# Kernel tuning notes

Hardware: AMD Instinct MI355X
Metric: run time of the kernel (lower is better)

Reference implementation:

```python
"""Hybrid bidirectional encoder trunk, two layers, applied to two request groups with shared weights.

Layer i uses token mixer (i mod 2): 0 = windowed grouped-query attention (+-128 tokens, ALiBi, per-head sink logit),
1 = 2-D neighbourhood attention over a GRID_W-wide token grid with a learned 2-D relative position bias.
In every layer 4 memory cross-attention heads run in parallel with the mixer heads (one combined input
projection, one output projection). Each layer is followed by a gated ConvFFN. Pre-RMSNorm, plain residuals,
final RMSNorm.

Inputs : x_prompt (BATCH, SEQ, D_MODEL), x_sample (DEC_BATCH, DEC_SEQ, D_MODEL),
         mem_prompt (BATCH, MEM_LEN, D_MODEL), mem_sample (DEC_BATCH, MEM_LEN, D_MODEL), weights.
Outputs: (y_prompt (BATCH, SEQ, D_MODEL), y_sample (DEC_BATCH, DEC_SEQ, D_MODEL)).
"""
import jax, jax.numpy as jnp
from jax import lax
import numpy as np

D_MODEL = 1024
BATCH = 32
SEQ = 2048
DEPTH = 2
DEC_BATCH = 1
DEC_SEQ = 16384

HEAD_DIM = 64
N_Q_HEADS = 12
N_KV_HEADS_A = 4
N_MEM_HEADS = 4
MEM_LEN = 256
WINDOW = 128
BLOCK = 128
GRID_W = 64
NA_ROWS_MAX = 8
NA_COLS = 16
D_FF = 2816
CONV_W = 3
EPS = 1e-6
NEG = -1e30
N_LAYERS_A = (DEPTH + 1) // 2
N_LAYERS_B = DEPTH // 2
Q_WIDTH = N_Q_HEADS * HEAD_DIM
KV_WIDTH_A = N_KV_HEADS_A * HEAD_DIM
MEM_WIDTH = N_MEM_HEADS * HEAD_DIM
IN_WIDTH_A = Q_WIDTH + 2 * KV_WIDTH_A + MEM_WIDTH
IN_WIDTH_B = 3 * Q_WIDTH + MEM_WIDTH
MIX_WIDTH = Q_WIDTH + MEM_WIDTH
RPB_ROWS = 2 * NA_ROWS_MAX - 1
RPB_COLS = 2 * NA_COLS - 1


def rms_norm(x, g):
    xf = x.astype(jnp.float32)
    y = xf * lax.rsqrt(jnp.mean(xf * xf, axis=-1, keepdims=True) + EPS)
    return (y * g.astype(jnp.float32)).astype(x.dtype)


def alibi_slopes(n):
    return jnp.asarray((2.0 ** (-8.0 * np.arange(1, n + 1, dtype=np.float32) / n)).astype(np.float32))


def window_gqa(q, k, v, sink):
    """q (B,T,Hq,d), k/v (B,T,Hkv,d), sink (Hq,) -> (B,T,Hq*d). Each query sees |t-s| <= WINDOW."""
    B, T, Hq, d = q.shape
    Hkv = k.shape[2]
    rep = Hq // Hkv
    nb = T // BLOCK
    kb_len = BLOCK + 2 * WINDOW
    kp = jnp.pad(k, ((0, 0), (WINDOW, WINDOW), (0, 0), (0, 0)))
    vp = jnp.pad(v, ((0, 0), (WINDOW, WINDOW), (0, 0), (0, 0)))
    qg = q.reshape(B, T, Hkv, rep, d)
    rel = jnp.arange(BLOCK)[:, None] - jnp.arange(kb_len)[None, :] + WINDOW
    in_window = jnp.abs(rel) <= WINDOW
    alibi = -alibi_slopes(Hq).reshape(Hkv, rep, 1, 1) * jnp.abs(rel).astype(jnp.float32)
    sink_f = sink.astype(jnp.float32).reshape(Hkv, rep, 1)
    scale = HEAD_DIM ** -0.5

    def one_block(j):
        start = j * BLOCK
        qb = lax.dynamic_slice_in_dim(qg, start, BLOCK, axis=1).astype(jnp.float32)
        kb = lax.dynamic_slice_in_dim(kp, start, kb_len, axis=1).astype(jnp.float32)
        vb = lax.dynamic_slice_in_dim(vp, start, kb_len, axis=1).astype(jnp.float32)
        s_pos = start - WINDOW + jnp.arange(kb_len)
        valid = in_window & ((s_pos >= 0) & (s_pos < T))[None, :]
        sc = jnp.einsum('bqgrd,bkgd->bgrqk', qb, kb) * scale + alibi
        sc = jnp.where(valid, sc, NEG)
        m = jnp.maximum(sc.max(axis=-1), sink_f)
        p = jnp.exp(sc - m[..., None])
        denom = p.sum(axis=-1) + jnp.exp(sink_f - m)
        o = jnp.einsum('bgrqk,bkgd->bqgrd', p, vb)
        o = o / jnp.transpose(denom, (0, 3, 1, 2))[..., None]
        return o.astype(q.dtype)

    out = lax.map(one_block, jnp.arange(nb))
    return jnp.moveaxis(out, 0, 1).reshape(B, T, Hq * d)


def neighbourhood_attn(q, k, v, rpb):
    """q/k/v (B,T,H,d), rpb (H,RPB_ROWS,RPB_COLS) -> (B,T,H*d). Token t sits at (t//GRID_W, t%GRID_W)."""
    B, T, H, d = q.shape
    rows = T // GRID_W
    kr = min(NA_ROWS_MAX, rows)
    qg = q.reshape(B, rows, GRID_W, H, d)
    kg = k.reshape(B, rows, GRID_W, H, d)
    vg = v.reshape(B, rows, GRID_W, H, d)
    cols = np.arange(GRID_W)
    c0 = np.clip(cols - NA_COLS // 2, 0, GRID_W - NA_COLS)
    col_idx = c0[:, None] + np.arange(NA_COLS)[None, :]
    dc = col_idx - cols[:, None]
    bias_cols = rpb.astype(jnp.float32)[:, :, dc + NA_COLS - 1]
    scale = HEAD_DIM ** -0.5

    def one_row(r):
        r0 = jnp.clip(r - kr // 2, 0, rows - kr)
        qr = lax.dynamic_index_in_dim(qg, r, axis=1, keepdims=False).astype(jnp.float32)
        kw = lax.dynamic_slice_in_dim(kg, r0, kr, axis=1)
        vw = lax.dynamic_slice_in_dim(vg, r0, kr, axis=1)
        kq = kw[:, :, col_idx].astype(jnp.float32)
        vq = vw[:, :, col_idx].astype(jnp.float32)
        dr = r0 + jnp.arange(kr) - r + NA_ROWS_MAX - 1
        bias = jnp.transpose(bias_cols[:, dr], (0, 2, 1, 3))
        sc = jnp.einsum('bchd,bicjhd->bhcij', qr, kq) * scale + bias[None]
        p = jax.nn.softmax(sc.reshape(B, H, GRID_W, kr * NA_COLS), axis=-1)
        p = p.reshape(B, H, GRID_W, kr, NA_COLS)
        o = jnp.einsum('bhcij,bicjhd->bchd', p, vq)
        return o.astype(q.dtype)

    out = lax.map(one_row, jnp.arange(rows))
    return jnp.moveaxis(out, 0, 1).reshape(B, T, H * d)


def memory_attn(qm, mem_n, w_mem_kv):
    """qm (B,T,Hm,d), mem_n (B,MEM_LEN,D) -> (B,T,Hm*d). Dense attention over the memory tokens."""
    B, T, Hm, d = qm.shape
    kv = mem_n @ w_mem_kv
    km, vm = jnp.split(kv, 2, axis=-1)
    km = km.reshape(B, -1, Hm, d).astype(jnp.float32)
    vm = vm.reshape(B, -1, Hm, d).astype(jnp.float32)
    sc = jnp.einsum('bthd,bmhd->bhtm', qm.astype(jnp.float32), km) * (HEAD_DIM ** -0.5)
    p = jax.nn.softmax(sc, axis=-1)
    o = jnp.einsum('bhtm,bmhd->bthd', p, vm)
    return o.reshape(B, T, Hm * d).astype(qm.dtype)


def conv_ffn(h, w_gate, w_up, conv_w, conv_b, w_down):
    """Gated MLP with a centred depthwise convolution (width CONV_W) on the gate branch before SiLU."""
    T = h.shape[1]
    g = h @ w_gate
    pad = CONV_W // 2
    gp = jnp.pad(g, ((0, 0), (pad, pad), (0, 0)))
    g = sum(gp[:, tap:tap + T] * conv_w[tap] for tap in range(CONV_W)) + conv_b
    return (jax.nn.silu(g) * (h @ w_up)) @ w_down


def trunk(x, mem, g_mix, g_mem, w_in_a, sink_a, w_in_b, rpb_b, w_mem_kv, w_o,
          g_ffn, w_gate, w_up, conv_w, conv_b, w_down, g_final):
    B, T, _ = x.shape
    for i in range(DEPTH):
        h = rms_norm(x, g_mix[i])
        mem_n = rms_norm(mem, g_mem[i])
        j = i // 2
        if i % 2 == 0:
            proj = h @ w_in_a[j]
            q, k, v, qm = jnp.split(proj, [Q_WIDTH, Q_WIDTH + KV_WIDTH_A, Q_WIDTH + 2 * KV_WIDTH_A], axis=-1)
            o_mix = window_gqa(q.reshape(B, T, N_Q_HEADS, HEAD_DIM),
                               k.reshape(B, T, N_KV_HEADS_A, HEAD_DIM),
                               v.reshape(B, T, N_KV_HEADS_A, HEAD_DIM), sink_a[j])
        else:
            proj = h @ w_in_b[j]
            q, k, v, qm = jnp.split(proj, [Q_WIDTH, 2 * Q_WIDTH, 3 * Q_WIDTH], axis=-1)
            o_mix = neighbourhood_attn(q.reshape(B, T, N_Q_HEADS, HEAD_DIM),
                                       k.reshape(B, T, N_Q_HEADS, HEAD_DIM),
                                       v.reshape(B, T, N_Q_HEADS, HEAD_DIM), rpb_b[j])
        o_mem = memory_attn(qm.reshape(B, T, N_MEM_HEADS, HEAD_DIM), mem_n, w_mem_kv[i])
        x = x + jnp.concatenate([o_mix, o_mem], axis=-1) @ w_o[i]
        h = rms_norm(x, g_ffn[i])
        x = x + conv_ffn(h, w_gate[i], w_up[i], conv_w[i], conv_b[i], w_down[i])
    return rms_norm(x, g_final)


def setup_inputs(seed: int = 0) -> dict:
    key = jax.random.key(seed)
    ks = jax.random.split(key, 20)
    f32 = jnp.float32

    def nrm(k, shape, scale):
        return jax.random.normal(k, shape, f32) * scale

    return {
        "x_prompt": nrm(ks[0], (BATCH, SEQ, D_MODEL), 1.0),
        "x_sample": nrm(ks[1], (DEC_BATCH, DEC_SEQ, D_MODEL), 1.0),
        "mem_prompt": nrm(ks[2], (BATCH, MEM_LEN, D_MODEL), 1.0),
        "mem_sample": nrm(ks[3], (DEC_BATCH, MEM_LEN, D_MODEL), 1.0),
        "g_mix": 1.0 + nrm(ks[4], (DEPTH, D_MODEL), 0.02),
        "g_mem": 1.0 + nrm(ks[5], (DEPTH, D_MODEL), 0.02),
        "w_in_a": nrm(ks[6], (N_LAYERS_A, D_MODEL, IN_WIDTH_A), D_MODEL ** -0.5),
        "sink_a": nrm(ks[7], (N_LAYERS_A, N_Q_HEADS), 0.5),
        "w_in_b": nrm(ks[8], (N_LAYERS_B, D_MODEL, IN_WIDTH_B), D_MODEL ** -0.5),
        "rpb_b": nrm(ks[9], (N_LAYERS_B, N_Q_HEADS, RPB_ROWS, RPB_COLS), 0.1),
        "w_mem_kv": nrm(ks[10], (DEPTH, D_MODEL, 2 * MEM_WIDTH), D_MODEL ** -0.5),
        "w_o": nrm(ks[11], (DEPTH, MIX_WIDTH, D_MODEL), MIX_WIDTH ** -0.5),
        "g_ffn": 1.0 + nrm(ks[12], (DEPTH, D_MODEL), 0.02),
        "w_gate": nrm(ks[13], (DEPTH, D_MODEL, D_FF), D_MODEL ** -0.5),
        "w_up": nrm(ks[14], (DEPTH, D_MODEL, D_FF), D_MODEL ** -0.5),
        "conv_w": nrm(ks[15], (DEPTH, CONV_W, D_FF), CONV_W ** -0.5),
        "conv_b": nrm(ks[16], (DEPTH, D_FF), 0.01),
        "w_down": nrm(ks[17], (DEPTH, D_FF, D_MODEL), D_FF ** -0.5),
        "g_final": 1.0 + nrm(ks[18], (D_MODEL,), 0.02),
    }


def reference(x_prompt, x_sample, mem_prompt, mem_sample, g_mix, g_mem, w_in_a, sink_a, w_in_b, rpb_b,
              w_mem_kv, w_o, g_ffn, w_gate, w_up, conv_w, conv_b, w_down, g_final):
    y_prompt = trunk(x_prompt, mem_prompt, g_mix, g_mem, w_in_a, sink_a, w_in_b, rpb_b, w_mem_kv, w_o,
                     g_ffn, w_gate, w_up, conv_w, conv_b, w_down, g_final)
    y_sample = trunk(x_sample, mem_sample, g_mix, g_mem, w_in_a, sink_a, w_in_b, rpb_b, w_mem_kv, w_o,
                     g_ffn, w_gate, w_up, conv_w, conv_b, w_down, g_final)
    return (y_prompt, y_sample)
```

## Files before the change

kernel.hip:

```cpp
#include <hip/hip_runtime.h>
#include <hip/hip_cooperative_groups.h>
#include <cstdio>
#include <cstdint>
namespace cg = cooperative_groups;

#ifndef PROBE_REP
#define PROBE_REP 0
#endif
#define NREP(k) (((PROBE_REP >> (k)) & 1) ? 2 : 1)
#ifndef MK_ONE_LAUNCH
#define MK_ONE_LAUNCH 1
#endif

namespace pg8 {
#define PG8_LAS __attribute__((address_space(3)))
typedef unsigned short bf16_t;
typedef short bf16x8 __attribute__((ext_vector_type(8)));
typedef float f32x4 __attribute__((ext_vector_type(4)));
typedef unsigned u32x4 __attribute__((ext_vector_type(4)));
typedef unsigned u32x2 __attribute__((ext_vector_type(2)));
constexpr int BM = 256, BK = 64, HALF = 128, HTB = HALF * BK * 2, STAGE_BYTES = 8 * HTB, NXCD = 8, WGM = 8;

__host__ __device__ __forceinline__ int lds_byte(int r, int c) { const int st = (r >> 4) * 2 + (c >> 5), rr = r & 15, cc = c & 31, ob = rr * 64 + cc * 2; return st * 1024 + (ob ^ (((ob >> 9) & 1) << 5)); }
__host__ __device__ __forceinline__ void stage_rc(int b, int& R, int& C) { const int st = b / 1024, sb = b % 1024, swz = sb ^ (((sb >> 9) & 1) << 5); R = (st >> 1) * 16 + swz / 64; C = (st & 1) * 32 + (swz % 64) / 2; }
// ... 294 lines not shown
            PG8_WAIT_L(8); PG8_BAR; PG8_WAIT_L(0); PG8_MMA(0, 0, At, B0); PG8_BAR; PG8_SCHED;
            PG8_LDB(B1, 0, 1); PG8_STAGE(PG8_SB(0, 0), b2, voffB);
            PG8_BAR; PG8_WAIT_L(0); PG8_MMA(0, 1, At, B1); PG8_BAR;
            PG8_LDA(At, 0, 1); PG8_STAGE(PG8_SA(0, 0), a2, voffA);
            PG8_BAR; PG8_WAIT_L(0); PG8_MMA(1, 0, At, B0); PG8_BAR; PG8_SCHED;
            PG8_STAGE(PG8_SB(0, 1), b2 + hstepB, voffB);
            PG8_WAIT_V(6); PG8_BAR; PG8_MMA(1, 1, At, B1); PG8_BAR;
            PG8_LDB(B0, 1, 0); PG8_SCHED; PG8_LDA(At, 1, 0); PG8_STAGE(PG8_SA(0, 1), a2 + hstepA, voffA);
            PG8_WAIT_L(8); PG8_BAR; PG8_WAIT_L(0); PG8_MMA(0, 0, At, B0); PG8_BAR; PG8_SCHED;
            PG8_LDB(B1, 1, 1); PG8_STAGE(PG8_SB(1, 0), b3, voffB);
            PG8_BAR; PG8_WAIT_L(0); PG8_MMA(0, 1, At, B1); PG8_BAR;
            PG8_LDA(At, 1, 1); PG8_STAGE(PG8_SA(1, 0), a3, voffA);
            PG8_BAR; PG8_WAIT_L(0); PG8_MMA(1, 0, At, B0); PG8_BAR; PG8_SCHED;
            PG8_STAGE(PG8_SB(1, 1), b3 + hstepB, voffB);
            PG8_WAIT_V(6); PG8_BAR; PG8_MMA(1, 1, At, B1); PG8_BAR;
            }
        }
        if constexpr (ALIGN_EPI) { if (wr == 0) PG8_BAR; }
        E(acc, cur, wr, wc, fr, fq);
        if (!has_next) break;
#pragma unroll
        for (int a = 0; a < 2; ++a)
#pragma unroll
            for (int b = 0; b < 2; ++b)
#pragma unroll
                for (int m = 0; m < 4; ++m)
#pragma unroll
                    for (int n = 0; n < 2; ++n) acc[a][b][m][n] = (f32x4){0.f, 0.f, 0.f, 0.f};
        cur = nxt; cA = nA; cB = nB; ++ui;
        if constexpr (ALIGN_EPI) { if (wr == 1) PG8_BAR; }
    }
    PG8_WAIT_V(0);
    if constexpr (!ALIGN_EPI) { if (wr == 0) PG8_BAR; }
    PG8_BAR;
#undef PG8_SA
#undef PG8_SB
#undef PG8_STAGE
#undef PG8_LDA
#undef PG8_LDB
#undef PG8_MMA
#undef PG8_WAIT_V
#undef PG8_WAIT_L
#undef PG8_BAR
#undef PG8_SCHED
}
}

#define LAS __attribute__((address_space(3)))
#define CAS __attribute__((address_space(4)))
typedef unsigned short bf16;
typedef float f32x4 __attribute__((ext_vector_type(4)));
typedef float f32x16 __attribute__((ext_vector_type(16)));
typedef short bf16x8 __attribute__((ext_vector_type(8)));
typedef short s16x4 __attribute__((ext_vector_type(4)));
typedef unsigned u32x4 __attribute__((ext_vector_type(4)));
typedef unsigned u32x2 __attribute__((ext_vector_type(2)));

constexpr int D = 1024, MTOK = 81920, MPROMPT = 65536, MMEM = 8448, FF = 2816;
constexpr int NTILE = MTOK / 256;
constexpr size_t MiB = 1u << 20;
constexpr size_t WS_CTL = 0, CTL_ZERO_BYTES = 131072;
constexpr int CW_PANEL = 4096;
constexpr size_t WS_XS = 110 * MiB + 768 * 1024;
constexpr size_t WS_WINA = 1 * MiB, WS_WINB = 4 * MiB, WS_WMKV = 9 * MiB, WS_WO = 11 * MiB, WS_WGU = 15 * MiB, WS_WD = 37 * MiB;
constexpr size_t WS_SS = 49 * MiB, WS_SSM = 55 * MiB, WS_MB = 56 * MiB, WS_MKV = 73 * MiB, WS_SB = 90 * MiB;
constexpr size_t WS_XB = 112 * MiB, WS_PROJ = 272 * MiB, WS_O = 672 * MiB, WS_ACT = 272 * MiB, WS_END = 832 * MiB;
static_assert(WS_WINA + (size_t)1536 * 1024 * 2 <= WS_WINB && WS_WINB + (size_t)2560 * 1024 * 2 <= WS_WMKV && WS_WMKV + (size_t)1024 * 1024 * 2 <= WS_WO && WS_WO + (size_t)2 * 1024 * 1024 * 2 <= WS_WGU &&
              WS_WGU + (size_t)2 * 5632 * 1024 * 2 <= WS_WD && WS_WD + (size_t)2 * 1024 * 2816 * 2 <= WS_SS && WS_SS + (size_t)MTOK * 16 <= WS_SSM && WS_SSM + (size_t)MMEM * 16 <= WS_MB &&
              WS_MB + (size_t)MMEM * 1024 * 2 <= WS_MKV && WS_MKV + (size_t)MMEM * 1024 * 2 <= WS_SB && WS_SB + (size_t)NTILE * 6 * FF * 4 <= WS_XB && WS_XB + (size_t)MTOK * 1024 * 2 <= WS_PROJ &&
              WS_PROJ + (size_t)MTOK * 2560 * 2 <= WS_O && WS_O + (size_t)MTOK * 1024 * 2 <= WS_END && WS_ACT + (size_t)MTOK * FF * 2 <= WS_END, "d_ws map");

static_assert((CW_PANEL + 64 * 320) * 4 <= (int)CTL_ZERO_BYTES && WS_SB + (size_t)NTILE * 6 * FF * 4 <= WS_XS && WS_XS + (size_t)320 * 4 * 256 * 4 <= WS_XB, "ctl / exchange map");
constexpr int LDS_X_OFF = 131072;
constexpr int MISC_OFF = 131072 + 2 * 17 * 128 * 4 + 512;
constexpr int LDS_BYTES = 131072 + 2 * 17 * 128 * 4 + 1024;
constexpr int NWAVES = 8;

__device__ __forceinline__ unsigned f2bf(float f) { unsigned u = __builtin_bit_cast(unsigned, f); return (u + 0x7fffu + ((u >> 16) & 1u)) >> 16; }
__device__ __forceinline__ unsigned pk2(float lo, float hi) { return f2bf(lo) | (f2bf(hi) << 16); }
__device__ __forceinline__ float wave_sum(float v) {
#pragma unroll
    for (int o = 1; o < 64; o <<= 1) v += __shfl_xor(v, o);
    return v;
}

#define XB_TMO      128
#define XB_XCNT(j)  (256  + 64 * (j))
#define XB_XSUB(j)  (1280 + 64 * (j))
#define XB_XGEN(j)  (2304 + 64 * (j))
#define XB_TOP      3328
#define XB_TOPGEN   3392
#define XCD_BAR_WORDS 3456
#define XB_SPIN_CAP (1u << 22)
__device__ __forceinline__ unsigned xb_ld(unsigned* p)              { return __hip_atomic_load(p, __ATOMIC_RELAXED, __HIP_MEMORY_SCOPE_AGENT); }
__device__ __forceinline__ unsigned xb_add(unsigned* p, unsigned v) { return __hip_atomic_fetch_add(p, v, __ATOMIC_RELAXED, __HIP_MEMORY_SCOPE_AGENT); }
__device__ __forceinline__ unsigned xb_xcc_id() { return (unsigned)__builtin_amdgcn_s_getreg((3 << 11) | 20) & 0xFu; }
#define XB_SPIN(cond, bar) do { unsigned _sp = 0; while (cond) { __builtin_amdgcn_s_sleep(1); \
    if ((++_sp & 255u) == 0u) { if (xb_ld(&(bar)[XB_TMO])) break; if (_sp > XB_SPIN_CAP) { atomicAdd(&(bar)[XB_TMO], 1u); break; } } } } while (0)
__device__ __forceinline__ void xcd_barrier_complete(unsigned* bar, unsigned x, unsigned& nloc, unsigned& nx) {
    const unsigned G = gridDim.x * gridDim.y * gridDim.z;
    unsigned sum, cnt, mine, sp = 0u;
    for (;;) {
        sum = 0u; cnt = 0u; mine = 0u;
#pragma unroll
        for (unsigned j = 0; j < 16; ++j) { const unsigned c = xb_ld(&bar[XB_XCNT(j)]); sum += c; cnt += (c > 0u) ? 1u : 0u; mine = (j == x) ? c : mine; }
        if (sum == G) break;
        __builtin_amdgcn_s_sleep(1);
        if ((++sp & 255u) == 0u) { if (xb_ld(&bar[XB_TMO])) break; if (sp > XB_SPIN_CAP) { atomicAdd(&bar[XB_TMO], 1u); break; } }
    }
    nloc = mine > 0u ? mine : 1u; nx = cnt > 0u ? cnt : 1u;
}
__device__ __forceinline__ void xcd_barrier(unsigned* bar, volatile __attribute__((address_space(3))) unsigned* st) {
    asm volatile("s_waitcnt vmcnt(0)" ::: "memory");
    __syncthreads();
    if (threadIdx.x == 0) {
        const unsigned x = xb_xcc_id();
        __builtin_amdgcn_s_waitcnt(0);
        unsigned nloc = st[0], nx = st[1];
        if (nloc == 0u) { xcd_barrier_complete(bar, x, nloc, nx); st[0] = nloc; st[1] = nx; }
        const unsigned old = xb_add(&bar[XB_XSUB(x)], 1u);
        const unsigned gen = old / nloc;
        if (old + 1u == (gen + 1u) * nloc) {
            __builtin_amdgcn_fence(__ATOMIC_RELEASE, "agent");
            asm volatile("s_waitcnt vmcnt(0)" ::: "memory");
            const unsigned og = xb_add(&bar[XB_TOP], 1u);
            const unsigned tg = og / nx;
            if (og + 1u == (tg + 1u) * nx) xb_add(&bar[XB_TOPGEN], 1u);
            else XB_SPIN(xb_ld(&bar[XB_TOPGEN]) == tg, bar);
            __builtin_amdgcn_fence(__ATOMIC_ACQUIRE, "agent");
            xb_add(&bar[XB_XGEN(x)], 1u);
            asm volatile("s_waitcnt vmcnt(0)" ::: "memory");
        } else {
            XB_SPIN(xb_ld(&bar[XB_XGEN(x)]) == gen, bar);
            __builtin_amdgcn_fence(__ATOMIC_ACQUIRE, "agent");
            asm volatile("s_waitcnt vmcnt(0)" ::: "memory");
        }
    }
    __syncthreads();
}

__device__ __forceinline__ void p0_transpose_item(const float* W, int K, int N, bf16* WT, int row_off, int mode, const float* gain, LAS float* scr, int item, int lane) {
    const int nblk = N / 32, kb = item / nblk, nb = item % nblk, k0 = 64 * kb, n0 = 32 * nb;
#pragma unroll 8
    for (int i = 0; i < 32; ++i) { const int kk = 2 * i + (lane >> 5); float v = W[(size_t)(k0 + kk) * N + n0 + (lane & 31)]; if (gain) v *= gain[k0 + kk]; scr[kk * 33 + (lane & 31)] = v; }
    asm volatile("s_waitcnt lgkmcnt(0)" ::: "memory");
    const int c = lane & 7;
    const int drow0 = (mode == 0) ? row_off + n0 : (n0 / 128) * 256 + ((n0 % 128) / 32) * 64 + (mode - 1) * 32;
#pragma unroll
    for (int j = 0; j < 4; ++j) { const int n = (lane >> 3) + 8 * j; const LAS float* s = scr + (8 * c) * 33 + n;
        u32x4 o; o.x = pk2(s[0 * 33], s[1 * 33]); o.y = pk2(s[2 * 33], s[3 * 33]); o.z = pk2(s[4 * 33], s[5 * 33]); o.w = pk2(s[6 * 33], s[7 * 33]);
        *(u32x4*)(WT + (size_t)(drow0 + n) * K + k0 + 8 * c) = o; }
    asm volatile("s_waitcnt lgkmcnt(0)" ::: "memory");
}
__device__ __forceinline__ void row_to_bf16(const float* xrow, bf16* orow, float* ssrow, int lane) {
    const f32x4* xr = (const f32x4*)xrow + lane;
    f32x4 v[4]; float s = 0.f;
#pragma unroll
    for (int j = 0; j < 4; ++j) { v[j] = xr[64 * j]; s += (v[j].x * v[j].x + v[j].y * v[j].y) + (v[j].z * v[j].z + v[j].w * v[j].w); }
    s = wave_sum(s);
    u32x2* o8 = (u32x2*)orow + lane;
#pragma unroll
    for (int j = 0; j < 4; ++j) { u32x2 w; w.x = pk2(v[j].x, v[j].y); w.y = pk2(v[j].z, v[j].w); o8[64 * j] = w; }
    if (lane == 0) *(f32x4*)ssrow = (f32x4){s, 0.f, 0.f, 0.f};
}

struct Args {
    const float* in[19]; float* out; unsigned char* ws; int ph_lo, ph_hi;
};

constexpr float LOG2E = 1.4426950408889634f;
constexpr float CSC = 0.125f * LOG2E;
#define MFMA32(a, b, c) __builtin_amdgcn_mfma_f32_32x32x16_bf16((a), (b), (c), 0, 0, 0)
__device__ __forceinline__ int crow(int i, int hi) { return (i & 3) + 8 * (i >> 2) + 4 * hi; }

template <int UN> struct VRegs { u32x4 a[UN], b[UN]; };
template <int UN> __device__ __forceinline__ void vt_load(VRegs<UN>& R, const bf16* Vbase, int pitch, int gk0, int kl_lo, int kl_hi) {
    const int npair = (kl_hi - kl_lo) >> 1, total = npair * 8;
    const unsigned rcp = (1u << 24) / (unsigned)npair + 1u;
#pragma unroll
    for (int uu = 0; uu < UN; ++uu) {
        const int idx = threadIdx.x + uu * NWAVES * 64;
        if (idx < total) {
            const int c = (int)(((unsigned)idx * rcp) >> 24), p = idx - c * npair, kl = kl_lo + 2 * p;
            const bf16* src = Vbase + (size_t)(gk0 + kl) * pitch + 8 * c;
            R.a[uu] = *(const u32x4*)src; R.b[uu] = *(const u32x4*)(src + pitch);
        }
    }
}
template <int UN> __device__ __forceinline__ void vt_store(const VRegs<UN>& R, LAS unsigned char* vt, int VS, int kl_lo, int kl_hi) {
    const int npair = (kl_hi - kl_lo) >> 1, total = npair * 8, rs = VS / 2;
    const unsigned rcp = (1u << 24) / (unsigned)npair + 1u;
#pragma unroll
    for (int uu = 0; uu < UN; ++uu) {
        const int idx = threadIdx.x + uu * NWAVES * 64;
        if (idx < total) {
            const int c = (int)(((unsigned)idx * rcp) >> 24), p = idx - c * npair, kl = kl_lo + 2 * p;
            LAS unsigned* dst = (LAS unsigned*)(vt + ((size_t)(8 * c) * VS + kl) * 2);
#pragma unroll
            for (int i = 0; i < 4; ++i) {
                dst[(2 * i) * rs] = (R.a[uu][i] & 0xffffu) | (R.b[uu][i] << 16);
                dst[(2 * i + 1) * rs] = (R.a[uu][i] >> 16) | (R.b[uu][i] & 0xffff0000u);
            }
        }
    }
}
template <int UN> struct KRegs { u32x4 a[UN]; };
template <int UN> __device__ __forceinline__ void kt_load(KRegs<UN>& R, const bf16* Kbase, int pitch, int gk0, int kl_lo, int kl_hi) {
    const int total = (kl_hi - kl_lo) * 8;
#pragma unroll
    for (int uu = 0; uu < UN; ++uu) {
        const int idx = threadIdx.x + uu * NWAVES * 64;
        if (idx < total) { const int kl = kl_lo + (idx >> 3), c = idx & 7; R.a[uu] = *(const u32x4*)(Kbase + (size_t)(gk0 + kl) * pitch + 8 * c); }
    }
}
template <int UN> __device__ __forceinline__ void kt_store(const KRegs<UN>& R, LAS unsigned char* kt, int kl_lo, int kl_hi) {
    const int total = (kl_hi - kl_lo) * 8;
#pragma unroll
    for (int uu = 0; uu < UN; ++uu) {
        const int idx = threadIdx.x + uu * NWAVES * 64;
        if (idx < total) { const int kl = kl_lo + (idx >> 3), c = idx & 7; *(LAS u32x4*)(kt + kl * 128 + ((c ^ ((kl >> 1) & 7)) << 4)) = R.a[uu]; }
    }
}
__device__ __forceinline__ void load_kfrag_lds(bf16x8 (&f)[4], const LAS unsigned char* kt, int kl  , int hi) {
    const LAS unsigned char* p = kt + kl * 128; const int sw = (kl >> 1) & 7;
#pragma unroll
    for (int ks = 0; ks < 4; ++ks) f[ks] = *(const LAS bf16x8*)(p + (((2 * ks + hi) ^ sw) << 4));
}
__device__ __forceinline__ void load_frag4(bf16x8 (&f)[4], const bf16* p) {
#pragma unroll
    for (int ks = 0; ks < 4; ++ks) f[ks] = *(const bf16x8*)(p + 16 * ks);
}
template <bool RAW = false>
__device__ __forceinline__ void attn_step(f32x16& s, float& m, float& l, f32x16 (&o)[2], const LAS unsigned char* vt, int VSb, int kb0, int lane) {
    float mxa = fmaxf(fmaxf(s[0], s[1]), s[2]), mxb = fmaxf(fmaxf(s[3], s[4]), s[5]);
    mxa = fmaxf(fmaxf(mxa, s[6]), s[7]); mxb = fmaxf(fmaxf(mxb, s[8]), s[9]); mxa = fmaxf(fmaxf(mxa, s[10]), s[11]); mxb = fmaxf(fmaxf(mxb, s[12]), s[13]); mxa = fmaxf(fmaxf(mxa, s[14]), s[15]);
    float mx = fmaxf(mxa, mxb);
    if constexpr (RAW) mx *= CSC;
    mx = fmaxf(mx, __shfl_xor(mx, 32));
    if (__any(mx > m + 8.0f)) {
        const float mn = fmaxf(m, mx);
        const float corr = __builtin_amdgcn_exp2f(m - mn);
        m = mn; l = l * corr;
#pragma unroll
        for (int d = 0; d < 2; ++d) o[d] = o[d] * corr;
    }
    float sum = 0.f;
#pragma unroll
    for (int i = 0; i < 16; ++i) { s[i] = __builtin_amdgcn_exp2f(RAW ? fmaf(s[i], CSC, -m) : s[i] - m); sum += s[i]; }
    sum += __shfl_xor(sum, 32);
    l = l + sum;
    bf16x8 pb[2];
#pragma unroll
    for (int st = 0; st < 2; ++st) {
        u32x4 w; w.x = pg8::cvt_pk_bf16(s[8 * st + 0], s[8 * st + 1]); w.y = pg8::cvt_pk_bf16(s[8 * st + 2], s[8 * st + 3]); w.z = pg8::cvt_pk_bf16(s[8 * st + 4], s[8 * st + 5]); w.w = pg8::cvt_pk_bf16(s[8 * st + 6], s[8 * st + 7]);
        pb[st] = __builtin_bit_cast(bf16x8, w);
    }
    const int dl = lane & 31, hi = lane >> 5;
#pragma unroll
    for (int db = 0; db < 2; ++db)
#pragma unroll
        for (int st = 0; st < 2; ++st) {
            const LAS unsigned char* p = vt + (size_t)(32 * db + dl) * VSb + (size_t)(kb0 + 16 * st + 4 * hi) * 2;
            const s16x4 a0 = *(const LAS s16x4*)p, a1 = *(const LAS s16x4*)(p + 16);
            const bf16x8 a = __builtin_shufflevector(a0, a1, 0, 1, 2, 3, 4, 5, 6, 7);
            o[db] = MFMA32(a, pb[st], o[db]);
        }
}
__device__ __forceinline__ void store_o(const f32x16 (&o)[2], float l, bf16* orow, int hi) {
    const float inv = 1.0f / l;
#pragma unroll
    for (int db = 0; db < 2; ++db)
#pragma unroll
        for (int ig = 0; ig < 4; ++ig) {
            u32x2 w; w.x = pg8::cvt_pk_bf16(o[db][4 * ig] * inv, o[db][4 * ig + 1] * inv); w.y = pg8::cvt_pk_bf16(o[db][4 * ig + 2] * inv, o[db][4 * ig + 3] * inv);
            *(u32x2*)(orow + 32 * db + 8 * ig + 4 * hi) = w;
        }
}
__device__ __forceinline__ void tile_seq(int pm, int& seq, int& jb, int& T, int& seqbase) {
    if (pm < 256) { seq = pm >> 3; jb = pm & 7; T = 2048; seqbase = seq * 2048; } else { seq = 32; jb = pm - 256; T = 16384; seqbase = MPROMPT; }
}

__device__ __forceinline__ void window_chunk(const LAS unsigned char* vt, int VSb, const LAS unsigned char* kt, const bf16x8 (&qf)[4], bf16* O, int seqbase, int T, int jb, int g, int r, int qc, float sink, int lane) {
    const int q = lane & 31, hi = lane >> 5, hq = 3 * g + r, t0 = 256 * jb + 32 * qc, t = t0 + q;
    const float slope2 = exp2f(-8.0f * (float)(hq + 1) / 12.0f) * LOG2E;
    float m = sink * LOG2E, l = 1.0f;
    f32x16 o[2];
#pragma unroll
    for (int i = 0; i < 16; ++i) { o[0][i] = 0.f; o[1][i] = 0.f; }
    const int kb_lo = (t0 / 32 - 4) > 0 ? (t0 / 32 - 4) : 0, kb_hi = (t0 / 32 + 4) < (T / 32 - 1) ? (t0 / 32 + 4) : (T / 32 - 1);
    for (int kb = kb_lo; kb <= kb_hi; ++kb) {
        const int kbl = 32 * kb - 256 * jb + 128;
        bf16x8 kf[4]; load_kfrag_lds(kf, kt, kbl + q, hi);
        f32x16 s;
#pragma unroll
        for (int i = 0; i < 16; ++i) s[i] = 0.f;
#pragma unroll
        for (int ks = 0; ks < 4; ++ks) s = MFMA32(kf[ks], qf[ks], s);
        const float base = (float)(t - 32 * kb - 4 * hi);
        if (kb != t0 / 32) {
            const float ks = (kb < t0 / 32) ? slope2 : -slope2, A = -ks * base;
#pragma unroll
            for (int i = 0; i < 16; ++i) s[i] = fmaf(s[i], CSC, fmaf((float)((i & 3) + 8 * (i >> 2)), ks, A));
        } else {
#pragma unroll
            for (int i = 0; i < 16; ++i) { const float d = base - (float)((i & 3) + 8 * (i >> 2)); s[i] = fmaf(s[i], CSC, -slope2 * fabsf(d)); }
        }
        if (kb == t0 / 32 - 4 || kb == t0 / 32 + 4) {
#pragma unroll
            for (int i = 0; i < 16; ++i) { const float d = base - (float)((i & 3) + 8 * (i >> 2)); if (fabsf(d) > 128.0f) s[i] = -INFINITY; }
        }
        attn_step(s, m, l, o, vt, VSb, kbl, lane);
    }
    store_o(o, l, O + (size_t)(seqbase + t) * 1024 + hq * 64, hi);
}
__device__ __forceinline__ void mem_chunk(const LAS unsigned char* vt, int VSb, const LAS unsigned char* kt, const bf16x8 (&qf)[4], bf16* obase, int row0, int lane) {
    const int q = lane & 31, hi = lane >> 5;
    float m = -1e30f, l = 0.f;
    f32x16 o[2];
#pragma unroll
    for (int i = 0; i < 16; ++i) { o[0][i] = 0.f; o[1][i] = 0.f; }
    for (int kb = 0; kb < 8; ++kb) {
// ... 35 lines not shown
    }
#undef NA_BLOCK
#undef NA_LOAD
    store_o(o, l, optr, hi);
}

#define LDS_BARRIER() do { asm volatile("s_waitcnt lgkmcnt(0)" ::: "memory"); __builtin_amdgcn_s_barrier(); asm volatile("" ::: "memory"); } while (0)
constexpr int MEM_KT_OFF = 34816;
__device__ __forceinline__ void mem_units(LAS unsigned char* lds, const bf16* proj, int qpitch, int qcol, const bf16* mkv, int layer, bf16* O, int wave, int lane, int vcu) {
    const int N = NTILE * 4, G = gridDim.x;
    VRegs<2> VR; KRegs<4> KR; bf16x8 qn[4];
    const int ql = (lane & 31), qh = 8 * (lane >> 5);
    if (vcu < N) { const int hm = vcu / NTILE, pm = vcu - hm * NTILE; int seq, jb, T, seqbase; tile_seq(pm, seq, jb, T, seqbase);
        vt_load<2>(VR, mkv + layer * 512 + 256 + hm * 64, 1024, seq * 256, 0, 256); kt_load<4>(KR, mkv + layer * 512 + hm * 64, 1024, seq * 256, 0, 256);
        load_frag4(qn, proj + qcol + hm * 64 + (size_t)(pm * 256 + 32 * wave + ql) * qpitch + qh); }
    for (int u = vcu; u < N; u += G) {
        const int hm = u / NTILE, pm = u - hm * NTILE; int seq, jb, T, seqbase; tile_seq(pm, seq, jb, T, seqbase);
        bf16x8 qf[4];
#pragma unroll
        for (int ks = 0; ks < 4; ++ks) qf[ks] = qn[ks];
        LDS_BARRIER();
        vt_store<2>(VR, lds, 260, 0, 256); kt_store<4>(KR, lds + MEM_KT_OFF, 0, 256);
        LDS_BARRIER();
        const int un = u + G;
        if (un < N) { const int hm2 = un / NTILE, pm2 = un - hm2 * NTILE; int seq2, jb2, T2, sb2; tile_seq(pm2, seq2, jb2, T2, sb2);
            vt_load<2>(VR, mkv + layer * 512 + 256 + hm2 * 64, 1024, seq2 * 256, 0, 256); kt_load<4>(KR, mkv + layer * 512 + hm2 * 64, 1024, seq2 * 256, 0, 256);
            load_frag4(qn, proj + qcol + hm2 * 64 + (size_t)(pm2 * 256 + 32 * wave + ql) * qpitch + qh); }
        mem_chunk(lds, 260 * 2, lds + MEM_KT_OFF, qf, O + 768 + hm * 64, pm * 256 + 32 * wave, lane);
    }
}

#define LOAD_ARGS() \
    const CAS Args* ap_ = (const CAS Args*)__builtin_amdgcn_kernarg_segment_ptr(); asm volatile("" : "+s"(ap_)); \
    unsigned char* ws = ap_->ws; float* out = ap_->out; (void)out; \
    bf16* WinA = (bf16*)(ws + WS_WINA); bf16* WinB = (bf16*)(ws + WS_WINB); bf16* Wmkv = (bf16*)(ws + WS_WMKV); bf16* Wo = (bf16*)(ws + WS_WO); bf16* Wgu = (bf16*)(ws + WS_WGU); bf16* Wd = (bf16*)(ws + WS_WD); \
    float* SS = (float*)(ws + WS_SS); float* SSM = (float*)(ws + WS_SSM); bf16* MB = (bf16*)(ws + WS_MB); bf16* MKV = (bf16*)(ws + WS_MKV); float* SB = (float*)(ws + WS_SB); \
    bf16* XB = (bf16*)(ws + WS_XB); bf16* PROJ = (bf16*)(ws + WS_PROJ); bf16* OB = (bf16*)(ws + WS_O); bf16* ACT = (bf16*)(ws + WS_ACT); \
    (void)WinA; (void)WinB; (void)Wmkv; (void)Wo; (void)Wgu; (void)Wd; (void)SS; (void)SSM; (void)MB; (void)MKV; (void)SB; (void)XB; (void)PROJ; (void)OB; (void)ACT;
#define ARG(k) (ap_->in[k])
template <int layer>
__device__ __forceinline__ void layer_phases(LAS unsigned char* lds, LAS float* ldsx, const int lo, const int hi_ph, const int G, const int bx) {
    int tid = threadIdx.x; asm volatile("" : "+v"(tid));
    const int lane = tid & 63, wave = __builtin_amdgcn_readfirstlane(tid >> 6);
#define IN(k) (lo <= (k) && (k) < hi_ph)
#define SEAM(k) do { if (IN(k) && IN((k) + 1)) { if ((k) == 0) cg::this_grid().sync(); else { const CAS Args* apb_ = (const CAS Args*)__builtin_amdgcn_kernarg_segment_ptr(); asm volatile("" : "+s"(apb_)); xcd_barrier((unsigned*)(apb_->ws + WS_CTL), (volatile LAS unsigned*)(lds + MISC_OFF)); } } } while (0)
        const int pb = 1 + 6 * layer;
        const int NP = layer == 0 ? 1536 : 2560;
        if (IN(pb)) {
            LOAD_ARGS();
            for (int rep = 0; rep < NREP(1); ++rep)
            { pg8::Gemm g{XB, layer == 0 ? WinA : WinB, MTOK, NP, D, 0}; pg8::StaticOrder S; S.init(MTOK, NP, G, bx);
              pg8::EpiScaleBf16 E{PROJ, NP, SS};
              pg8::gemm_phase<pg8::EpiScaleBf16, pg8::StaticOrder>(lds, g, S, E); }
            { pg8::Gemm g{MB, Wmkv + (size_t)layer * 512 * 1024, MMEM, 512, D, 0}; pg8::StaticOrder S; S.init(MMEM, 512, G, (bx + G / 2) % G);
              pg8::EpiScaleBf16 E{MKV + layer * 512, 1024, SSM};
              pg8::gemm_phase<pg8::EpiScaleBf16, pg8::StaticOrder>(lds, g, S, E); }
        }
        SEAM(pb);
        if (IN(pb + 1)) {
            LOAD_ARGS();
            const float* sink_a = ARG(7); const float* rpb_b = ARG(9);
            const int vcu = (G % 8 == 0) ? (bx % 8) * (G / 8) + bx / 8 : bx;
            if (layer == 0) {
                {
                    const int N = NTILE * 4;
                    VRegs<4> VR; KRegs<8> KR; bf16x8 qn[4]; LAS unsigned char* ktw = lds + 69632;
                    if (vcu < N) { const int g = vcu / NTILE, pm = vcu - g * NTILE; int seq, jb, T, seqbase; tile_seq(pm, seq, jb, T, seqbase);
                        const int kl_lo = (jb == 0) ? 128 : 0; int kl_hi = T - 256 * jb + 128; kl_hi = kl_hi > 512 ? 512 : kl_hi;
                        vt_load<4>(VR, PROJ + 1024 + g * 64, 1536, seqbase + 256 * jb - 128, kl_lo, kl_hi); kt_load<8>(KR, PROJ + 768 + g * 64, 1536, seqbase + 256 * jb - 128, kl_lo, kl_hi);
                        { const int c0_ = 3 * wave, r0_ = c0_ >> 3, qc0_ = c0_ & 7; load_frag4(qn, PROJ + (size_t)(seqbase + 256 * jb + 32 * qc0_ + (lane & 31)) * 1536 + (3 * g + r0_) * 64 + 8 * (lane >> 5)); } }
                    for (int u = vcu; u < N; u += G) {
                        const int g = u / NTILE, pm = u - g * NTILE; int seq, jb, T, seqbase; tile_seq(pm, seq, jb, T, seqbase);
                        const int kl_lo = (jb == 0) ? 128 : 0; int kl_hi = T - 256 * jb + 128; kl_hi = kl_hi > 512 ? 512 : kl_hi;
                        LDS_BARRIER();
                        vt_store<4>(VR, lds, 516, kl_lo, kl_hi); kt_store<8>(KR, ktw, kl_lo, kl_hi);
                        LDS_BARRIER();
                        const int un = u + G;
                        if (un < N) { const int g2 = un / NTILE, pm2 = un - g2 * NTILE; int seq2, jb2, T2, sb2; tile_seq(pm2, seq2, jb2, T2, sb2);
                            const int kl_lo2 = (jb2 == 0) ? 128 : 0; int kl_hi2 = T2 - 256 * jb2 + 128; kl_hi2 = kl_hi2 > 512 ? 512 : kl_hi2;
                            vt_load<4>(VR, PROJ + 1024 + g2 * 64, 1536, sb2 + 256 * jb2 - 128, kl_lo2, kl_hi2); kt_load<8>(KR, PROJ + 768 + g2 * 64, 1536, sb2 + 256 * jb2 - 128, kl_lo2, kl_hi2); }
#pragma unroll 1
                        for (int i = 0; i < 3; ++i) { const int cidx = 3 * wave + i, r = cidx >> 3, qc = cidx & 7;
                            bf16x8 qf[4];
#pragma unroll
                            for (int ks = 0; ks < 4; ++ks) qf[ks] = qn[ks];
                            {
                                int u2 = u, i2 = i + 1; if (i2 == 3) { i2 = 0; u2 = u + G; }
                                if (u2 < N) { const int g2 = u2 / NTILE, pm2 = u2 - g2 * NTILE; int seq2, jb2, T2, sb2; tile_seq(pm2, seq2, jb2, T2, sb2);
                                    const int c2 = 3 * wave + i2, r2 = c2 >> 3, qc2 = c2 & 7;
                                    load_frag4(qn, PROJ + (size_t)(sb2 + 256 * jb2 + 32 * qc2 + (lane & 31)) * 1536 + (3 * g2 + r2) * 64 + 8 * (lane >> 5)); }
                            }
                            window_chunk(lds, 516 * 2, ktw, qf, OB, seqbase, T, jb, g, r, qc, sink_a[3 * g + r], lane); }
                    }
                }
                mem_units(lds, PROJ, 1536, 1280, MKV, 0, OB, wave, lane, vcu);
            } else {
                LAS float* rpbL = (LAS float*)(lds + 98304);
                {
                    const int N = NTILE * 12;
                    VRegs<6> VR; float rpbv = 0.f; bf16x8 qn[4], kn0[4];
#define NA_QK(uu_) { NA_DESC(uu_, hq_, jbq_, sbq_, rowsq_, kloq_, khiq_); (void)kloq_; (void)khiq_; const int rpq_ = wave >> 2, aq_ = wave & 3, qq_ = lane & 31, hiq_ = lane >> 5; \
                        const int rAq_ = 4 * jbq_ + 2 * rpq_, rowq_ = rAq_ + (qq_ >> 4), cq_ = 16 * aq_ + (qq_ & 15); int col0q_ = 16 * aq_ - 8; col0q_ = col0q_ < 0 ? 0 : col0q_; col0q_ = col0q_ > 32 ? 32 : col0q_; \
                        int krq_ = rAq_ - 4; krq_ = krq_ < 0 ? 0 : krq_; krq_ = krq_ > rowsq_ - 8 ? rowsq_ - 8 : krq_; \
                        const bf16* kpq_ = PROJ + 768 + hq_ * 64 + 8 * hiq_ + (size_t)(sbq_ + krq_ * 64 + col0q_ + qq_) * 2560; \
                        load_frag4(qn, PROJ + (size_t)(sbq_ + rowq_ * 64 + cq_) * 2560 + hq_ * 64 + 8 * hiq_); load_frag4(kn0, kpq_); }
#define NA_DESC(uu_, h_, jb_, sb_, rows_, klo_, khi_) const int h_ = (uu_) / NTILE; int jb_, sb_, rows_, klo_, khi_; { const int pm_ = (uu_) - h_ * NTILE; int seq_, T_; tile_seq(pm_, seq_, jb_, T_, sb_); rows_ = T_ / 64; \
                        klo_ = 4 * jb_ - 4; klo_ = klo_ < 0 ? 0 : klo_; klo_ = klo_ > rows_ - 8 ? rows_ - 8 : klo_; khi_ = 4 * jb_ + 3 - 4; khi_ = khi_ < 0 ? 0 : khi_; khi_ = khi_ > rows_ - 8 ? rows_ - 8 : khi_; khi_ += 8; }
                    if (vcu < N) { NA_DESC(vcu, h0, jb0, sb0, rows0, klo0, khi0);
                        vt_load<6>(VR, PROJ + 1536 + h0 * 64, 2560, sb0 + klo0 * 64, 0, (khi0 - klo0) * 64); { const int tr = tid >> 5, tc = tid & 31; rpbv = (tr < 15 && tc < 31) ? rpb_b[h0 * 465 + tr * 31 + tc] * LOG2E : -INFINITY; } NA_QK(vcu); }
                    for (int u = vcu; u < N; u += G) {
                        NA_DESC(u, h, jb, seqbase, rows, klo, khi);
                        const int rp = wave >> 2, a = wave & 3, q = lane & 31, hi = lane >> 5;
                        const int rA = 4 * jb + 2 * rp, row_q = rA + (q >> 4), c = 16 * a + (q & 15);
                        int col0 = 16 * a - 8; col0 = col0 < 0 ? 0 : col0; col0 = col0 > 32 ? 32 : col0;
                        int r0q = row_q - 4; r0q = r0q < 0 ? 0 : r0q; r0q = r0q > rows - 8 ? rows - 8 : r0q;
                        int kr_lo = rA - 4; kr_lo = kr_lo < 0 ? 0 : kr_lo; kr_lo = kr_lo > rows - 8 ? rows - 8 : kr_lo;
                        int kr_hi = rA + 1 - 4; kr_hi = kr_hi < 0 ? 0 : kr_hi; kr_hi = kr_hi > rows - 8 ? rows - 8 : kr_hi; kr_hi += 7;
                        const bf16* kptr = PROJ + 768 + h * 64 + 8 * hi + (size_t)(seqbase + kr_lo * 64 + col0 + q) * 2560;
                        bf16x8 qf[4], kf[4], kf1[4];
#pragma unroll
                        for (int ks = 0; ks < 4; ++ks) { qf[ks] = qn[ks]; kf[ks] = kn0[ks]; }
                        load_frag4(kf1, kptr + (size_t)64 * 2560);
                        LDS_BARRIER();
                        vt_store<6>(VR, lds, 708, 0, (khi - klo) * 64);
                        rpbL[tid] = rpbv;
                        LDS_BARRIER();
                        const int un = u + G;
                        if (un < N) { NA_DESC(un, h2, jb2, sb2, rows2, klo2, khi2);
                            vt_load<6>(VR, PROJ + 1536 + h2 * 64, 2560, sb2 + klo2 * 64, 0, (khi2 - klo2) * 64); { const int tr = tid >> 5, tc = tid & 31; rpbv = (tr < 15 && tc < 31) ? rpb_b[h2 * 465 + tr * 31 + tc] * LOG2E : -INFINITY; } NA_QK(un); }
                        na_chunk(lds, 708 * 2, rpbL, kptr, OB + (size_t)(seqbase + row_q * 64 + c) * 1024 + h * 64, qf, kf, kf1, row_q, c, col0, r0q, kr_lo, kr_hi, klo, lane);
                    }
#undef NA_QK
#undef NA_DESC
                }
                mem_units(lds, PROJ, 2560, 2304, MKV, 1, OB, wave, lane, vcu);
            }
        }
        SEAM(pb + 1);
        if (IN(pb + 2)) {
            LOAD_ARGS();
            pg8::Gemm g{OB, Wo + (size_t)layer * 1024 * 1024, MTOK, D, D, 0}; pg8::StaticOrder S; S.init(MTOK, D, G, bx);
            pg8::EpiResid E{XB, SS, ldsx};
            pg8::gemm_phase<pg8::EpiResid, pg8::StaticOrder>(lds, g, S, E);
        }
        SEAM(pb + 2);
        if (IN(pb + 3)) {
            LOAD_ARGS();
            const float* conv_w = ARG(15); const float* conv_b = ARG(16);
            pg8::Gemm g{XB, Wgu + (size_t)layer * 5632 * 1024, MTOK, 5632, D, 0}; pg8::StaticOrder S; S.init(MTOK, 5632, G, bx);
            pg8::EpiGateUp E{ACT, SS, conv_w + (size_t)layer * 3 * FF, conv_b + (size_t)layer * FF, SB, ldsx};
            if (tid < 128) { ldsx[tid] = 0.f; ldsx[(17 + 16) * 128 + tid] = 0.f; }
            __syncthreads();
            for (int rep = 0; rep < NREP(6); ++rep) pg8::gemm_phase<pg8::EpiGateUp, pg8::StaticOrder>(lds, g, S, E);
        }
        SEAM(pb + 3);
        if (IN(pb + 4)) {
            LOAD_ARGS();
            const float* conv_w = ARG(15);
            const float* cw = conv_w + (size_t)layer * 3 * FF;
            for (int idx = bx * (NWAVES * 64) + tid; idx < NTILE * 2 * FF; idx += G * NWAVES * 64) {
                const int col = idx % FF, pw = idx / FF, pm = pw >> 1, which = pw & 1;
                const float part = SB[(size_t)(pw * 3 + 1) * FF + col], uu = SB[(size_t)(pw * 3 + 2) * FF + col];
                const bool seq_start = (pm < 256) ? ((pm & 7) == 0) : (pm == 256);
                const bool seq_end = (pm < 256) ? ((pm & 7) == 7) : (pm == NTILE - 1);
                float c = part;
                if (which == 0) { if (!seq_start) c += cw[col] * SB[(size_t)(((pm - 1) * 2 + 1) * 3) * FF + col]; }
                else { if (!seq_end) c += cw[2 * FF + col] * SB[(size_t)(((pm + 1) * 2) * 3) * FF + col]; }
                const float sg = 1.0f / (1.0f + __builtin_amdgcn_exp2f(-LOG2E * c));
                ACT[pg8::ilv_off(pm * 256 + (which ? 255 : 0), col, FF)] = (bf16)f2bf(c * sg * uu);
            }
        }
        SEAM(pb + 4);
        if (IN(pb + 5)) {
            LOAD_ARGS();
            pg8::Gemm g{ACT, Wd + (size_t)layer * 1024 * FF, MTOK, D, FF, 1}; pg8::StaticOrder S; S.init(MTOK, D, G, bx);
            if constexpr (layer == 0) {
                pg8::EpiResid E{XB, SS, ldsx};
                pg8::gemm_phase<pg8::EpiResid, pg8::StaticOrder>(lds, g, S, E);
            } else {
                pg8::EpiFinal E{XB, out, ARG(18), (float*)(ws + WS_XS), (unsigned*)(ws + WS_CTL) + CW_PANEL, ldsx};
                pg8::gemm_phase<pg8::EpiFinal, pg8::StaticOrder>(lds, g, S, E);
            }
        }
        if constexpr (layer == 0) { SEAM(pb + 5); }
#undef IN
#undef SEAM
}

__global__ void __launch_bounds__(NWAVES * 64, 2) mega_fwd(Args args) {
    extern __shared__ __attribute__((aligned(16))) unsigned char lds_raw[];
    LAS unsigned char* lds = (LAS unsigned char*)lds_raw;
    const int G = gridDim.x, bx = blockIdx.x;
    if (threadIdx.x < 16) ((volatile LAS unsigned*)(lds + MISC_OFF))[threadIdx.x] = 0u;
    __syncthreads();
    { const CAS Args* apc_ = (const CAS Args*)__builtin_amdgcn_kernarg_segment_ptr(); if (apc_->ph_hi - apc_->ph_lo > 1 && threadIdx.x == 0) (void)xb_add((unsigned*)(apc_->ws + WS_CTL) + XB_XCNT(xb_xcc_id()), 1u); }
#define PHASE_TID() int tid = threadIdx.x; asm volatile("" : "+v"(tid)); const int lane = tid & 63, wave = __builtin_amdgcn_readfirstlane(tid >> 6); (void)lane; (void)wave;
    LAS float* ldsx = (LAS float*)(lds + LDS_X_OFF);

    int lo, hi_ph; { const CAS Args* ap0 = (const CAS Args*)__builtin_amdgcn_kernarg_segment_ptr(); lo = ap0->ph_lo; hi_ph = ap0->ph_hi; }
#define IN(k) (lo <= (k) && (k) < hi_ph)
#define SEAM(k) do { if (IN(k) && IN((k) + 1)) { if ((k) == 0) cg::this_grid().sync(); else { const CAS Args* apb_ = (const CAS Args*)__builtin_amdgcn_kernarg_segment_ptr(); asm volatile("" : "+s"(apb_)); xcd_barrier((unsigned*)(apb_->ws + WS_CTL), (volatile LAS unsigned*)(lds + MISC_OFF)); } } } while (0)

    if (IN(0)) {
        LOAD_ARGS(); PHASE_TID();
        const float* x_prompt = ARG(0); const float* x_sample = ARG(1); const float* mem_prompt = ARG(2); const float* mem_sample = ARG(3); const float* g_mix = ARG(4); const float* g_mem = ARG(5);
        const float* w_in_a = ARG(6); const float* w_in_b = ARG(8); const float* w_mem_kv = ARG(10); const float* w_o = ARG(11); const float* g_ffn = ARG(12); const float* w_gate = ARG(13); const float* w_up = ARG(14); const float* w_down = ARG(17);
        LAS float* scr = (LAS float*)(lds + wave * 16384);
        const int gw = bx * NWAVES + wave, NGW = G * NWAVES;
        constexpr int I_INA = 16 * 48, I_INB = 16 * 80, I_MKV = 16 * 16, I_O = 16 * 32, I_G = 16 * 88, I_D = 44 * 32;
        constexpr int NITEMS = I_INA + I_INB + 2 * I_MKV + 2 * I_O + 4 * I_G + 2 * I_D;
        for (int rep = 0; rep < NREP(0); ++rep) {
        for (int it = gw; it < NITEMS; it += NGW) {
            int r = it;
            if (r < I_INA) { p0_transpose_item(w_in_a, 1024, 1536, WinA, 0, 0, g_mix, scr, r, lane); continue; } r -= I_INA;
            if (r < I_INB) { p0_transpose_item(w_in_b, 1024, 2560, WinB, 0, 0, g_mix + 1024, scr, r, lane); continue; } r -= I_INB;
            if (r < 2 * I_MKV) { const int li = r / I_MKV; p0_transpose_item(w_mem_kv + (size_t)li * 1024 * 512, 1024, 512, Wmkv, li * 512, 0, g_mem + li * 1024, scr, r % I_MKV, lane); continue; } r -= 2 * I_MKV;
            if (r < 2 * I_O) { const int li = r / I_O; p0_transpose_item(w_o + (size_t)li * 1024 * 1024, 1024, 1024, Wo + (size_t)li * 1024 * 1024, 0, 0, nullptr, scr, r % I_O, lane); continue; } r -= 2 * I_O;
            if (r < 4 * I_G) { const int li = r / (2 * I_G), rr = r % (2 * I_G), isup = rr / I_G;
                p0_transpose_item((isup ? w_up : w_gate) + (size_t)li * 1024 * FF, 1024, FF, Wgu + (size_t)li * 5632 * 1024, 0, 1 + isup, g_ffn + li * 1024, scr, rr % I_G, lane); continue; } r -= 4 * I_G;
            { const int li = r / I_D; p0_transpose_item(w_down + (size_t)li * FF * 1024, FF, 1024, Wd + (size_t)li * 1024 * FF, 0, 0, nullptr, scr, r % I_D, lane); }
        }
        for (int m = gw; m < MTOK + MMEM; m += NGW) {
            if (m < MTOK) { const float* xr = m < MPROMPT ? x_prompt + (size_t)m * D : x_sample + (size_t)(m - MPROMPT) * D; row_to_bf16(xr, XB + (size_t)m * D, SS + (size_t)m * 4, lane); }
            else { const int mm = m - MTOK; const float* xr = mm < 8192 ? mem_prompt + (size_t)mm * D : mem_sample + (size_t)(mm - 8192) * D; row_to_bf16(xr, MB + (size_t)mm * D, SSM + (size_t)mm * 4, lane); }
        }
        }
    }
    SEAM(0);

    layer_phases<0>(lds, ldsx, lo, hi_ph, G, bx);
    layer_phases<1>(lds, ldsx, lo, hi_ph, G, bx);
#undef IN
#undef SEAM
}

constexpr int N_PHASES = 13;
extern "C" void kernel_launch(void* const* d_in, const int* in_sizes, int n_in, void* d_out, int out_size, void* d_ws, size_t ws_size, hipStream_t stream) {
    static int grid = 0;
    if (grid == 0) {
        if (n_in != 19 || out_size != MTOK * D || ws_size < WS_END) { fprintf(stderr, "kernel_launch: unexpected shapes n_in %d out %d ws %zu\n", n_in, out_size, ws_size); grid = -1; return; }
        int dev = 0, cus = 0, per_cu = 0;
        if (hipGetDevice(&dev) != hipSuccess || hipDeviceGetAttribute(&cus, hipDeviceAttributeMultiprocessorCount, dev) != hipSuccess) { grid = -1; return; }
        if (hipFuncSetAttribute((const void*)mega_fwd, hipFuncAttributeMaxDynamicSharedMemorySize, LDS_BYTES) != hipSuccess) { fprintf(stderr, "kernel_launch: hipFuncSetAttribute failed\n"); grid = -1; return; }
        if (hipOccupancyMaxActiveBlocksPerMultiprocessor(&per_cu, (const void*)mega_fwd, NWAVES * 64, LDS_BYTES) != hipSuccess || per_cu < 1) { fprintf(stderr, "kernel_launch: occupancy query says %d\n", per_cu); per_cu = 1; }
        (void)hipGetLastError();
        grid = cus * 1;
    }
    if (grid < 0) return;
    if (hipMemsetAsync((char*)d_ws + WS_CTL, 0, CTL_ZERO_BYTES, stream) != hipSuccess) { fprintf(stderr, "kernel_launch: memset failed\n"); return; }
    Args a{};
    for (int i = 0; i < 19; ++i) a.in[i] = (const float*)d_in[i];
    a.out = (float*)d_out; a.ws = (unsigned char*)d_ws;
#if MK_ONE_LAUNCH
    a.ph_lo = 0; a.ph_hi = N_PHASES;
    void* kargs[] = {&a};
    hipError_t e = hipLaunchCooperativeKernel((const void*)mega_fwd, dim3(grid), dim3(NWAVES * 64), kargs, LDS_BYTES, stream);
    if (e != hipSuccess) fprintf(stderr, "cooperative launch failed: %s (grid %d)\n", hipGetErrorString(e), grid);
#else
    for (int p = 0; p < N_PHASES; ++p) { a.ph_lo = p; a.ph_hi = p + 1; hipLaunchKernelGGL(mega_fwd, dim3(grid), dim3(NWAVES * 64), LDS_BYTES, stream, a); }
#endif
}
```

Measured before the change: 4.779 ms.

## Defer layer-1 weight conversion into layer-0 gate/up phase on half the blocks

Phase 0 now converts and transposes only layer-0 weights to bf16. The layer-1 weight conversion runs after the layer-0 gate/up GEMM, on the upper half of the workgroups. This shortens the serial prologue and hides the layer-1 conversion behind the GEMM tail, before the barrier. The risk is load imbalance: those blocks may delay the next barrier if the GEMM does not leave them slack.

```diff
diff --git a/kernel.hip b/kernel.hip
--- a/kernel.hip
+++ b/kernel.hip
@@ -470,6 +470,7 @@
         *(u32x4*)(WT + (size_t)(drow0 + n) * K + k0 + 8 * c) = o; }
     asm volatile("s_waitcnt lgkmcnt(0)" ::: "memory");
 }
+template <int L> __device__ __forceinline__ void convert_layer_weights(const float* const (&in)[19], unsigned char* ws, LAS float* scr, int start, int stride, int lane);
 __device__ __forceinline__ void row_to_bf16(const float* xrow, bf16* orow, float* ssrow, int lane) {
     const f32x4* xr = (const f32x4*)xrow + lane;
     f32x4 v[4]; float s = 0.f;
@@ -485,6 +486,21 @@
 struct Args {
     const float* in[19]; float* out; unsigned char* ws; int ph_lo, ph_hi;
 };
+
+template <int L> __device__ __forceinline__ void convert_layer_weights(const float* const (&in)[19], unsigned char* ws, LAS float* scr, int start, int stride, int lane) {
+    const float* g_mix = in[4]; const float* g_mem = in[5]; const float* w_in = L == 0 ? in[6] : in[8]; const float* w_mem_kv = in[10]; const float* w_o = in[11];
+    const float* g_ffn = in[12]; const float* w_gate = in[13]; const float* w_up = in[14]; const float* w_down = in[17];
+    bf16* Win = (bf16*)(ws + (L == 0 ? WS_WINA : WS_WINB)); bf16* Wmkv = (bf16*)(ws + WS_WMKV); bf16* Wo = (bf16*)(ws + WS_WO); bf16* Wgu = (bf16*)(ws + WS_WGU); bf16* Wd = (bf16*)(ws + WS_WD);
+    constexpr int NIN = L == 0 ? 1536 : 2560, I_IN = 16 * (NIN / 32), I_MKV = 16 * 16, I_O = 16 * 32, I_G = 16 * 88, I_D = 44 * 32, NIT = I_IN + I_MKV + I_O + 2 * I_G + I_D;
+    for (int it = start; it < NIT; it += stride) {
+        int r = it;
+        if (r < I_IN) { p0_transpose_item(w_in, 1024, NIN, Win, 0, 0, g_mix + L * 1024, scr, r, lane); continue; } r -= I_IN;
+        if (r < I_MKV) { p0_transpose_item(w_mem_kv + (size_t)L * 1024 * 512, 1024, 512, Wmkv, L * 512, 0, g_mem + L * 1024, scr, r, lane); continue; } r -= I_MKV;
+        if (r < I_O) { p0_transpose_item(w_o + (size_t)L * 1024 * 1024, 1024, 1024, Wo + (size_t)L * 1024 * 1024, 0, 0, nullptr, scr, r, lane); continue; } r -= I_O;
+        if (r < 2 * I_G) { const int isup = r / I_G; p0_transpose_item((isup ? w_up : w_gate) + (size_t)L * 1024 * FF, 1024, FF, Wgu + (size_t)L * 5632 * 1024, 0, 1 + isup, g_ffn + L * 1024, scr, r % I_G, lane); continue; } r -= 2 * I_G;
+        p0_transpose_item(w_down + (size_t)L * FF * 1024, FF, 1024, Wd + (size_t)L * 1024 * FF, 0, 0, nullptr, scr, r, lane);
+    }
+}
 
 constexpr float LOG2E = 1.4426950408889634f;
 constexpr float CSC = 0.125f * LOG2E;
@@ -826,6 +842,14 @@
             if (tid < 128) { ldsx[tid] = 0.f; ldsx[(17 + 16) * 128 + tid] = 0.f; }
             __syncthreads();
             for (int rep = 0; rep < NREP(6); ++rep) pg8::gemm_phase<pg8::EpiGateUp, pg8::StaticOrder>(lds, g, S, E);
+            if constexpr (layer == 0) {
+                if (bx >= G / 2) {
+                    const float* inp[19];
+#pragma unroll
+                    for (int i_ = 0; i_ < 19; ++i_) inp[i_] = ARG(i_);
+                    convert_layer_weights<1>(inp, ws, (LAS float*)(lds + wave * 16384), (bx - G / 2) * NWAVES + wave, (G - G / 2) * NWAVES, lane);
+                }
+            }
         }
         SEAM(pb + 3);
         if (IN(pb + 4)) {
@@ -881,19 +905,11 @@
         const float* w_in_a = ARG(6); const float* w_in_b = ARG(8); const float* w_mem_kv = ARG(10); const float* w_o = ARG(11); const float* g_ffn = ARG(12); const float* w_gate = ARG(13); const float* w_up = ARG(14); const float* w_down = ARG(17);
         LAS float* scr = (LAS float*)(lds + wave * 16384);
         const int gw = bx * NWAVES + wave, NGW = G * NWAVES;
-        constexpr int I_INA = 16 * 48, I_INB = 16 * 80, I_MKV = 16 * 16, I_O = 16 * 32, I_G = 16 * 88, I_D = 44 * 32;
-        constexpr int NITEMS = I_INA + I_INB + 2 * I_MKV + 2 * I_O + 4 * I_G + 2 * I_D;
         for (int rep = 0; rep < NREP(0); ++rep) {
-        for (int it = gw; it < NITEMS; it += NGW) {
-            int r = it;
-            if (r < I_INA) { p0_transpose_item(w_in_a, 1024, 1536, WinA, 0, 0, g_mix, scr, r, lane); continue; } r -= I_INA;
-            if (r < I_INB) { p0_transpose_item(w_in_b, 1024, 2560, WinB, 0, 0, g_mix + 1024, scr, r, lane); continue; } r -= I_INB;
-            if (r < 2 * I_MKV) { const int li = r / I_MKV; p0_transpose_item(w_mem_kv + (size_t)li * 1024 * 512, 1024, 512, Wmkv, li * 512, 0, g_mem + li * 1024, scr, r % I_MKV, lane); continue; } r -= 2 * I_MKV;
-            if (r < 2 * I_O) { const int li = r / I_O; p0_transpose_item(w_o + (size_t)li * 1024 * 1024, 1024, 1024, Wo + (size_t)li * 1024 * 1024, 0, 0, nullptr, scr, r % I_O, lane); continue; } r -= 2 * I_O;
-            if (r < 4 * I_G) { const int li = r / (2 * I_G), rr = r % (2 * I_G), isup = rr / I_G;
-                p0_transpose_item((isup ? w_up : w_gate) + (size_t)li * 1024 * FF, 1024, FF, Wgu + (size_t)li * 5632 * 1024, 0, 1 + isup, g_ffn + li * 1024, scr, rr % I_G, lane); continue; } r -= 4 * I_G;
-            { const int li = r / I_D; p0_transpose_item(w_down + (size_t)li * FF * 1024, FF, 1024, Wd + (size_t)li * 1024 * FF, 0, 0, nullptr, scr, r % I_D, lane); }
-        }
+        { const float* inp[19];
+#pragma unroll
+          for (int i_ = 0; i_ < 19; ++i_) inp[i_] = ARG(i_);
+          convert_layer_weights<0>(inp, ws, scr, gw, NGW, lane); }
         for (int m = gw; m < MTOK + MMEM; m += NGW) {
             if (m < MTOK) { const float* xr = m < MPROMPT ? x_prompt + (size_t)m * D : x_sample + (size_t)(m - MPROMPT) * D; row_to_bf16(xr, XB + (size_t)m * D, SS + (size_t)m * 4, lane); }
             else { const int mm = m - MTOK; const float* xr = mm < 8192 ? mem_prompt + (size_t)mm * D : mem_sample + (size_t)(mm - 8192) * D; row_to_bf16(xr, MB + (size_t)mm * D, SSM + (size_t)mm * 4, lane); }
```

Measured after the change: 4.745 ms. No clear change (-0.7%).
